# Kernel tuning notes

Hardware: AMD Instinct MI355X
Metric: run time of the kernel (lower is better)

## Reference

```python
"""Hybrid decoder trunk: DEPTH layers, each with parallel head groups (Hymba-style).

Every layer:
  h = RMSNorm_pre(x)
  z = h @ W_in                       (ONE combined projection, columns partitioned)
    attention group : q, k, v          (8 heads x 64, NoPE)
    RWKV-7 group    : r, k, v          (8 heads x 64) + low-rank down-projections
                      for decay w, in-context rate a, output gate g (+ value-residual gate
                      for layers > 0); a per-column token shift (width-2 causal mix)
                      is applied to all RWKV-7 columns
  A = causal LongNet-style dilated sliding-window attention, branches (128,1),(512,4),
      (2048,16), keys gathered by stride, branch outputs combined by their softmax
      denominators; then RMSNorm over the attention group
  R = RWKV-7 time mixing (data-dependent decay, vector-valued in-context-rate state
      update, per-head GroupNorm, bonus term, output gate, value residual to layer 0)
  x = x + RMSNorm_post(concat[A, R] @ W_out)
  x = x + RMSNorm_post(relu(RMSNorm_pre(x) @ W_up)^2 @ W_down)
Input x: (BATCH, SEQ, D_MODEL) float32. Output: (BATCH, SEQ, D_MODEL).
"""
import math
import jax, jax.numpy as jnp
from jax import lax

D_MODEL = 1024
BATCH = 8
SEQ = 4096
DEPTH = 4

HEAD_DIM = 64
D_ATTN = D_MODEL // 2
D_RWKV = D_MODEL - D_ATTN
D_MIX = D_ATTN + D_RWKV
N_ATTN_HEADS = D_ATTN // HEAD_DIM
N_RWKV_HEADS = D_RWKV // HEAD_DIM
DILATED_BRANCHES = ((128, 1), (512, 4), (2048, 16))
Q_BLOCK = 128
LORA_DECAY = 32
LORA_AAA = 32
LORA_MV = 32
LORA_GATE = 96
D_FF = 4 * D_MODEL
NORM_EPS = 1e-6
GN_EPS = 64e-5
N_SHIFT = 3 * D_RWKV + LORA_DECAY + LORA_AAA + LORA_GATE
N_COLS_FIRST = 3 * D_ATTN + N_SHIFT
N_COLS_REST = N_COLS_FIRST + LORA_MV


def _rms_norm(x, g):
    xf = x.astype(jnp.float32)
    y = xf * lax.rsqrt(jnp.mean(xf * xf, axis=-1, keepdims=True) + NORM_EPS)
    return (y * g.astype(jnp.float32)).astype(x.dtype)


def _token_shift(z, mu):
    prev = jnp.pad(z, ((0, 0), (1, 0), (0, 0)))[:, :-1]
    return z + (prev - z) * mu


def _dilated_branch(q, k, v, window, dilation):
    """One (window, dilation) branch. q,k,v: (B,S,H,Dh) float32.
    Query t attends to t, t-d, t-2d, ..., t-window (causal). Keys are gathered by
    stride (phase split t = i*d + r), then a banded block sweep over the sub-sequence.
    Returns running max m (B,S,H), denominator l (B,S,H), numerator acc (B,S,H,Dh)."""
    B, S, H, Dh = q.shape
    L = S // dilation
    K = window // dilation
    qb = math.gcd(L, Q_BLOCK)
    nb = L // qb

    def phase(t):
        return t.reshape(B, L, dilation, H, Dh).transpose(0, 2, 3, 1, 4)

    qs, ks, vs = phase(q), phase(k), phase(v)
    pad = ((0, 0), (0, 0), (0, 0), (K, 0), (0, 0))
    kp, vp = jnp.pad(ks, pad), jnp.pad(vs, pad)
    idx = jnp.arange(nb)[:, None] * qb + jnp.arange(qb + K)[None, :]
    kb = kp[:, :, :, idx, :]
    vb = vp[:, :, :, idx, :]
    qblk = qs.reshape(B, dilation, H, nb, qb, Dh)
    s = jnp.einsum('bdhnqc,bdhnkc->bdhnqk', qblk, kb) * (1.0 / math.sqrt(Dh))
    j = jnp.arange(qb)[:, None]
    m_idx = jnp.arange(qb + K)[None, :]
    dist = j + K - m_idx
    blk = jnp.arange(nb)[:, None, None]
    valid = (dist >= 0) & (dist <= K) & (blk * qb + m_idx - K >= 0)
    s = jnp.where(valid, s, -jnp.inf)
    m = jnp.max(s, axis=-1)
    p = jnp.exp(s - m[..., None])
    l = jnp.sum(p, axis=-1)
    acc = jnp.einsum('bdhnqk,bdhnkc->bdhnqc', p, vb)
    acc = acc.reshape(B, dilation, H, L, Dh).transpose(0, 3, 1, 2, 4).reshape(B, S, H, Dh)
    m = m.reshape(B, dilation, H, L).transpose(0, 3, 1, 2).reshape(B, S, H)
    l = l.reshape(B, dilation, H, L).transpose(0, 3, 1, 2).reshape(B, S, H)
    return m, l, acc


def _dilated_attention(q, k, v):
    B, S, _ = q.shape
    heads = lambda t: t.astype(jnp.float32).reshape(B, S, N_ATTN_HEADS, HEAD_DIM)
    qh, kh, vh = heads(q), heads(k), heads(v)
    outs = [_dilated_branch(qh, kh, vh, w, d) for (w, d) in DILATED_BRANCHES]
    m_all = jnp.maximum(jnp.maximum(outs[0][0], outs[1][0]), outs[2][0])
    num = sum(jnp.exp(m - m_all)[..., None] * acc for (m, l, acc) in outs)
    den = sum(jnp.exp(m - m_all) * l for (m, l, acc) in outs)
    o = num / den[..., None]
    return o.reshape(B, S, D_ATTN).astype(q.dtype)


def _rwkv7_scan(r, w, k, v, kk, b):
    """All (B,S,H,N) float32. State S (B,H,N_v,N_k):
    S_t = S_{t-1} diag(w_t) - (S_{t-1} kk_t)(kk_t*a_t)^T + v_t k_t^T ; y_t = S_t r_t."""
    B, S, H, N = r.shape

    def step(state, inp):
        r_t, w_t, k_t, v_t, kk_t, b_t = inp
        sa = jnp.einsum('bhij,bhj->bhi', state, kk_t)
        state = (state * w_t[:, :, None, :]
                 - sa[..., None] * b_t[:, :, None, :]
                 + v_t[..., None] * k_t[:, :, None, :])
        y = jnp.einsum('bhij,bhj->bhi', state, r_t)
        return state, y

    xs = tuple(jnp.moveaxis(t, 1, 0) for t in (r, w, k, v, kk, b))
    state0 = jnp.zeros((B, H, N, N), jnp.float32)
    _, ys = lax.scan(step, state0, xs)
    return jnp.moveaxis(ys, 0, 1)


def _rwkv7(r, k, v, xw, xa, xg, w0, w_up, a0, a_up, g_up, k_k, k_a, r_k, gn_w, gn_b):
    B, S, _ = r.shape
    H, N = N_RWKV_HEADS, HEAD_DIM
    f32 = jnp.float32
    heads = lambda t: t.astype(f32).reshape(B, S, H, N)
    logw = -jax.nn.softplus(-(w0 + jnp.tanh(xw) @ w_up).astype(f32)) - 0.5
    decay = jnp.exp(-jnp.exp(logw))
    a = jax.nn.sigmoid((a0 + xa @ a_up).astype(f32))
    g = (jax.nn.sigmoid(xg) @ g_up).astype(f32)
    kk = heads(k * k_k)
    kk = kk / jnp.maximum(jnp.sqrt(jnp.sum(kk * kk, axis=-1, keepdims=True)), 1e-12)
    k_mod = k.astype(f32) * (1.0 + (a - 1.0) * k_a.astype(f32))
    rh, kh, vh, ah, wh = heads(r), heads(k_mod), heads(v), heads(a), heads(decay)
    y = _rwkv7_scan(rh, wh, kh, vh, kk, kk * ah)
    mean = jnp.mean(y, axis=-1, keepdims=True)
    var = jnp.mean(jnp.square(y - mean), axis=-1, keepdims=True)
    yn = ((y - mean) * lax.rsqrt(var + GN_EPS)).reshape(B, S, D_RWKV)
    yn = yn * gn_w.astype(f32) + gn_b.astype(f32)
    bonus = jnp.sum(rh * kh * r_k.astype(f32), axis=-1, keepdims=True) * vh
    out = (yn + bonus.reshape(B, S, D_RWKV)) * g
    return out.astype(r.dtype)


def setup_inputs(seed: int = 0) -> dict:
    key = jax.random.key(seed)
    ks = iter(jax.random.split(key, 40))
    f32 = jnp.float32
    nrm = lambda shape, scale: jax.random.normal(next(ks), shape, f32) * scale
    gain = lambda shape: 1.0 + nrm(shape, 0.05)
    L1 = DEPTH - 1
    return {
        "x": nrm((BATCH, SEQ, D_MODEL), 1.0),
        "norm_mix_pre": gain((DEPTH, D_MODEL)),
        "norm_mix_post": gain((DEPTH, D_MODEL)),
        "norm_ffn_pre": gain((DEPTH, D_MODEL)),
        "norm_ffn_post": gain((DEPTH, D_MODEL)),
        "w_in_first": nrm((D_MODEL, N_COLS_FIRST), D_MODEL ** -0.5),
        "w_in_rest": nrm((L1, D_MODEL, N_COLS_REST), D_MODEL ** -0.5),
        "mu_shift": jax.random.uniform(next(ks), (DEPTH, N_SHIFT), f32),
        "mu_shift_mv": jax.random.uniform(next(ks), (L1, LORA_MV), f32),
        "attn_out_gain": gain((DEPTH, D_ATTN)),
        "decay_w0": jax.random.uniform(next(ks), (DEPTH, D_RWKV), f32, -5.0, 0.0),
        "decay_up": nrm((DEPTH, LORA_DECAY, D_RWKV), 0.5 * LORA_DECAY ** -0.5),
        "aaa_a0": nrm((DEPTH, D_RWKV), 0.1),
        "aaa_up": nrm((DEPTH, LORA_AAA, D_RWKV), 0.5 * LORA_AAA ** -0.5),
        "mv_v0": nrm((L1, D_RWKV), 0.5),
        "mv_up": nrm((L1, LORA_MV, D_RWKV), 0.5 * LORA_MV ** -0.5),
        "gate_up": nrm((DEPTH, LORA_GATE, D_RWKV), LORA_GATE ** -0.5),
        "k_k": 0.85 + nrm((DEPTH, D_RWKV), 0.1),
        "k_a": 1.0 + nrm((DEPTH, D_RWKV), 0.1),
        "r_k": nrm((DEPTH, N_RWKV_HEADS, HEAD_DIM), 0.1),
        "gn_w": gain((DEPTH, D_RWKV)),
        "gn_b": nrm((DEPTH, D_RWKV), 0.02),
        "w_out": nrm((DEPTH, D_MIX, D_MODEL), D_MIX ** -0.5),
        "w_ffn_up": nrm((DEPTH, D_MODEL, D_FF), D_MODEL ** -0.5),
        "w_ffn_down": nrm((DEPTH, D_FF, D_MODEL), D_FF ** -0.5),
    }


def reference(x, norm_mix_pre, norm_mix_post, norm_ffn_pre, norm_ffn_post,
              w_in_first, w_in_rest, mu_shift, mu_shift_mv, attn_out_gain,
              decay_w0, decay_up, aaa_a0, aaa_up, mv_v0, mv_up, gate_up,
              k_k, k_a, r_k, gn_w, gn_b, w_out, w_ffn_up, w_ffn_down):
    v_first = None
    o0, o1, o2 = 3 * D_RWKV, 3 * D_RWKV + LORA_DECAY, 3 * D_RWKV + LORA_DECAY + LORA_AAA
    for i in range(DEPTH):
        h = _rms_norm(x, norm_mix_pre[i])
        z = h @ (w_in_first if i == 0 else w_in_rest[i - 1])
        q = z[..., 0:D_ATTN]
        k = z[..., D_ATTN:2 * D_ATTN]
        v = z[..., 2 * D_ATTN:3 * D_ATTN]
        zs = _token_shift(z[..., 3 * D_ATTN:3 * D_ATTN + N_SHIFT], mu_shift[i])
        r_r = zs[..., 0:D_RWKV]
        k_r = zs[..., D_RWKV:2 * D_RWKV]
        v_r = zs[..., 2 * D_RWKV:3 * D_RWKV]
        xw = zs[..., o0:o1]
        xa = zs[..., o1:o2]
        xg = zs[..., o2:N_SHIFT]
        if i == 0:
            v_first = v_r
        else:
            xmv = _token_shift(z[..., N_COLS_FIRST:], mu_shift_mv[i - 1])
            vgate = jax.nn.sigmoid(mv_v0[i - 1] + xmv @ mv_up[i - 1])
            v_r = v_r + (v_first - v_r) * vgate
        attn = _rms_norm(_dilated_attention(q, k, v), attn_out_gain[i])
        rw = _rwkv7(r_r, k_r, v_r, xw, xa, xg, decay_w0[i], decay_up[i], aaa_a0[i],
                    aaa_up[i], gate_up[i], k_k[i], k_a[i], r_k[i], gn_w[i], gn_b[i])
        mixed = jnp.concatenate([attn, rw], axis=-1) @ w_out[i]
        x = x + _rms_norm(mixed, norm_mix_post[i])
        h = _rms_norm(x, norm_ffn_pre[i])
        f = jnp.square(jax.nn.relu(h @ w_ffn_up[i])) @ w_ffn_down[i]
        x = x + _rms_norm(f, norm_ffn_post[i])
    return x
```

## Files before the change

### kernel.hip

```cpp
#include <hip/hip_runtime.h>
#include <hip/hip_cooperative_groups.h>
#include <cstdio>
#include <cstdint>
namespace cg = cooperative_groups;
#ifndef MK_MULTI
#define MK_MULTI 0
#endif
namespace pg8 {
#define PG8_LAS __attribute__((address_space(3)))
typedef unsigned short bf16_t;
typedef short bf16x8 __attribute__((ext_vector_type(8)));
typedef float f32x4 __attribute__((ext_vector_type(4)));
typedef unsigned u32x4 __attribute__((ext_vector_type(4)));
constexpr int BM = 256, BK = 64, HALF = 128, HTB = HALF * BK * 2  , STAGE_BYTES = 8 * HTB, NXCD = 8, WGM = 8;

__host__ __device__ __forceinline__ int lds_byte(int r, int c) { const int st = (r >> 4) * 2 + (c >> 5), rr = r & 15, cc = c & 31, ob = rr * 64 + cc * 2; return st * 1024 + (ob ^ (((ob >> 9) & 1) << 5)); }
__host__ __device__ __forceinline__ void stage_rc(int b, int& R, int& C) { const int st = b / 1024, sb = b % 1024, swz = sb ^ (((sb >> 9) & 1) << 5); R = (st >> 1) * 16 + swz / 64; C = (st & 1) * 32 + (swz % 64) / 2; }
__host__ __device__ __forceinline__ int perm32(int rho) { const int n = rho >> 4, i = rho & 15; return 8 * (i >> 2) + 4 * n + (i & 3); }

struct Unit { int pm, pn; };
struct Gemm { const bf16_t* A; const bf16_t* Bt; int M, N, K; };
struct StaticOrder {
    int nM, nN, nwg, G, c;
    __host__ __device__ void init(int M, int N, int G_, int c_) { nM = M / BM; nN = N / BM; nwg = nM * nN; G = G_; c = c_; }
// ... 36 lines not shown
    for (int i = 0; i < 2; ++i) { int R, C; stage_rc(tid * 16 + i * 8192, R, C); const int Rb = Epi::PERM ? ((R & ~31) + perm32(R & 31)) : R;
        voffA[i] = (unsigned)(R * K + C) * 2u; voffB[i] = (unsigned)(Rb * K + C) * 2u; }
    const size_t kstep = (size_t)(BK * 2);
    const size_t hstep = (size_t)HALF * K * 2;
    const size_t tstep = 2 * hstep;
    const unsigned ldsw = (unsigned)wid * 1024u;
    const int aoff = lds_byte(wr * 64 + fr, fq * 8), boff = lds_byte(wc * 32 + fr, fq * 8);
#define PG8_SA(b, h) (((b) * 2 + (h)) * HTB)
#define PG8_SB(b, h) ((4 + (b) * 2 + (h)) * HTB)
#define PG8_STAGE(bufoff, gbase, voff) do { _Pragma("unroll") for (int _i = 0; _i < 2; ++_i) \
        __builtin_amdgcn_global_load_lds((const unsigned*)((const char*)(gbase) + (voff)[_i]), (PG8_LAS unsigned*)(lds + (bufoff) + ldsw + _i * 8192), 16, 0, 0); } while (0)
#define PG8_LDA(dst, b, h) do { _Pragma("unroll") for (int m = 0; m < 4; ++m) _Pragma("unroll") for (int k = 0; k < 2; ++k) dst[m][k] = *(const PG8_LAS bf16x8*)(lds + PG8_SA(b, h) + aoff + m * 2048 + k * 1024); } while (0)
#define PG8_LDB(dst, b, h) do { _Pragma("unroll") for (int n = 0; n < 2; ++n) _Pragma("unroll") for (int k = 0; k < 2; ++k) dst[n][k] = *(const PG8_LAS bf16x8*)(lds + PG8_SB(b, h) + boff + n * 2048 + k * 1024); } while (0)
#define PG8_MMA(ai, bj, At, Bt) do { __builtin_amdgcn_s_setprio(1); _Pragma("unroll") for (int m = 0; m < 4; ++m) _Pragma("unroll") for (int n = 0; n < 2; ++n) _Pragma("unroll") for (int k = 0; k < 2; ++k) \
        acc[ai][bj][m][n] = __builtin_amdgcn_mfma_f32_16x16x32_bf16(Bt[n][k], At[m][k], acc[ai][bj][m][n], 0, 0, 0); __builtin_amdgcn_s_setprio(0); } while (0)
#define PG8_WAIT_V(n) asm volatile("s_waitcnt vmcnt(" #n ")" ::: "memory")
#define PG8_WAIT_L(n) asm volatile("s_waitcnt lgkmcnt(" #n ")" ::: "memory")
#define PG8_BAR __builtin_amdgcn_s_barrier()
#define PG8_SCHED __builtin_amdgcn_sched_barrier(0)
    Unit cur, nxt; int ui = 0;
    if (!S.next(0, cur)) return;
    f32x4 acc[2][2][4][2];
#pragma unroll
    for (int a = 0; a < 2; ++a)
#pragma unroll
        for (int b = 0; b < 2; ++b)
#pragma unroll
            for (int m = 0; m < 4; ++m)
#pragma unroll
                for (int n = 0; n < 2; ++n) acc[a][b][m][n] = (f32x4){0.f, 0.f, 0.f, 0.f};
    bf16x8 At[4][2], B0[2][2], B1[2][2];
    const char* cA = (const char*)g.A + (size_t)cur.pm * tstep; const char* cB = (const char*)g.Bt + (size_t)cur.pn * tstep;
    S.a_ready(cur);
    if constexpr (SP2) {
        PG8_STAGE(PG8_SB(0, 0), cB, voffB); PG8_STAGE(PG8_SB(0, 1), cB + hstep, voffB); PG8_STAGE(PG8_SA(0, 0), cA, voffA); PG8_STAGE(PG8_SA(0, 1), cA + hstep, voffA);
        if (wr == 1) PG8_BAR;
        PG8_WAIT_V(2); PG8_BAR;
        PG8_STAGE(PG8_SB(1, 0), cB + kstep, voffB); PG8_STAGE(PG8_SA(1, 0), cA + kstep, voffA); PG8_STAGE(PG8_SB(1, 1), cB + hstep + kstep, voffB);
        PG8_WAIT_V(6); PG8_BAR;
    } else {
        PG8_STAGE(PG8_SB(0, 0), cB, voffB); PG8_STAGE(PG8_SA(0, 0), cA, voffA); PG8_STAGE(PG8_SB(0, 1), cB + hstep, voffB); PG8_STAGE(PG8_SA(0, 1), cA + hstep, voffA);
        if (wr == 1) PG8_BAR;
        PG8_WAIT_V(4); PG8_BAR;
        PG8_STAGE(PG8_SB(1, 0), cB + kstep, voffB); PG8_STAGE(PG8_SA(1, 0), cA + kstep, voffA); PG8_STAGE(PG8_SB(1, 1), cB + hstep + kstep, voffB);
        PG8_WAIT_V(6); PG8_BAR;
    }
    for (;;) {
        const bool has_next = S.next(ui + 1, nxt);
        const char* nA = has_next ? (const char*)g.A + (size_t)nxt.pm * tstep : cA; const char* nB = has_next ? (const char*)g.Bt + (size_t)nxt.pn * tstep : cB;
        for (int t = 0; t < nt; t += 2) {
            const bool last = (t == nt - 2);
            const char* a1 = cA + (size_t)(t + 1) * kstep;
            const char* a2 = last ? nA : cA + (size_t)(t + 2) * kstep; const char* b2 = last ? nB : cB + (size_t)(t + 2) * kstep;
            const char* a3 = a2 + kstep; const char* b3 = b2 + kstep;
            if (last && has_next) S.a_ready(nxt);
            if constexpr (SP2) {
            PG8_LDB(B0, 0, 0); PG8_LDB(B1, 0, 1); PG8_SCHED; PG8_LDA(At, 0, 0); PG8_STAGE(PG8_SA(1, 1), a1 + hstep, voffA);
            PG8_WAIT_V(8); PG8_WAIT_L(0); PG8_BAR; PG8_MMA(0, 0, At, B0); PG8_MMA(0, 1, At, B1); PG8_BAR; PG8_SCHED;
            PG8_LDA(At, 0, 1); PG8_STAGE(PG8_SB(0, 0), b2, voffB); PG8_STAGE(PG8_SB(0, 1), b2 + hstep, voffB); PG8_STAGE(PG8_SA(0, 0), a2, voffA);
            PG8_WAIT_V(8); PG8_WAIT_L(0); PG8_BAR; PG8_MMA(1, 0, At, B0); PG8_MMA(1, 1, At, B1); PG8_BAR; PG8_SCHED;
            PG8_LDB(B0, 1, 0); PG8_LDB(B1, 1, 1); PG8_SCHED; PG8_LDA(At, 1, 0); PG8_STAGE(PG8_SA(0, 1), a2 + hstep, voffA);
            PG8_WAIT_V(8); PG8_WAIT_L(0); PG8_BAR; PG8_MMA(0, 0, At, B0); PG8_MMA(0, 1, At, B1); PG8_BAR; PG8_SCHED;
            PG8_LDA(At, 1, 1); PG8_STAGE(PG8_SB(1, 0), b3, voffB); PG8_STAGE(PG8_SB(1, 1), b3 + hstep, voffB); PG8_STAGE(PG8_SA(1, 0), a3, voffA);
            PG8_WAIT_V(8); PG8_WAIT_L(0); PG8_BAR; PG8_MMA(1, 0, At, B0); PG8_MMA(1, 1, At, B1); PG8_BAR; PG8_SCHED;
            } else {
            PG8_LDB(B0, 0, 0); PG8_SCHED; PG8_LDA(At, 0, 0); PG8_STAGE(PG8_SA(1, 1), a1 + hstep, voffA);
            PG8_WAIT_L(8); PG8_BAR; PG8_WAIT_L(0); PG8_MMA(0, 0, At, B0); PG8_BAR; PG8_SCHED;
            PG8_LDB(B1, 0, 1); PG8_STAGE(PG8_SB(0, 0), b2, voffB);
            PG8_BAR; PG8_WAIT_L(0); PG8_MMA(0, 1, At, B1); PG8_BAR;
            PG8_LDA(At, 0, 1); PG8_STAGE(PG8_SA(0, 0), a2, voffA);
            PG8_BAR; PG8_WAIT_L(0); PG8_MMA(1, 0, At, B0); PG8_BAR; PG8_SCHED;
            PG8_STAGE(PG8_SB(0, 1), b2 + hstep, voffB);
            PG8_WAIT_V(6); PG8_BAR; PG8_MMA(1, 1, At, B1); PG8_BAR;
            PG8_LDB(B0, 1, 0); PG8_SCHED; PG8_LDA(At, 1, 0); PG8_STAGE(PG8_SA(0, 1), a2 + hstep, voffA);
            PG8_WAIT_L(8); PG8_BAR; PG8_WAIT_L(0); PG8_MMA(0, 0, At, B0); PG8_BAR; PG8_SCHED;
            PG8_LDB(B1, 1, 1); PG8_STAGE(PG8_SB(1, 0), b3, voffB);
            PG8_BAR; PG8_WAIT_L(0); PG8_MMA(0, 1, At, B1); PG8_BAR;
            PG8_LDA(At, 1, 1); PG8_STAGE(PG8_SA(1, 0), a3, voffA);
            PG8_BAR; PG8_WAIT_L(0); PG8_MMA(1, 0, At, B0); PG8_BAR; PG8_SCHED;
            PG8_STAGE(PG8_SB(1, 1), b3 + hstep, voffB);
            PG8_WAIT_V(6); PG8_BAR; PG8_MMA(1, 1, At, B1); PG8_BAR;
            }
        }
        if constexpr (ALIGN_EPI) { if (wr == 0) PG8_BAR; }
        if constexpr (!Epi::AFTER_DRAIN) { E(acc, cur, wr, wc, fr, fq); S.done(cur); }
        if (!has_next) break;
#pragma unroll
        for (int a = 0; a < 2; ++a)
#pragma unroll
            for (int b = 0; b < 2; ++b)
#pragma unroll
                for (int m = 0; m < 4; ++m)
#pragma unroll
                    for (int n = 0; n < 2; ++n) acc[a][b][m][n] = (f32x4){0.f, 0.f, 0.f, 0.f};
        cur = nxt; cA = nA; cB = nB; ++ui;
        if constexpr (ALIGN_EPI) { if (wr == 1) PG8_BAR; }
    }
    PG8_WAIT_V(0);
    if constexpr (!ALIGN_EPI) { if (wr == 0) PG8_BAR; }
    PG8_BAR;
    if constexpr (Epi::AFTER_DRAIN) { E.fused(acc, cur, wr, wc, fr, fq, lds, wid, lane); S.done(cur); }
#undef PG8_SA
#undef PG8_SB
#undef PG8_STAGE
#undef PG8_LDA
#undef PG8_LDB
#undef PG8_MMA
#undef PG8_WAIT_V
#undef PG8_WAIT_L
#undef PG8_BAR
#undef PG8_SCHED
}
}
constexpr int NB = 8, SEQ = 4096, DM = 1024, NT = NB * SEQ, DEPTH = 4, DFF = 4096;
constexpr int NZ = 3328;
constexpr int ZQ = 0, ZK = 512, ZV = 1024, ZR = 1536, ZKR = 2048, ZVR = 2560, ZXW = 3072, ZMV = 3232;
constexpr size_t MiB = 1u << 20;
constexpr size_t WS_WIN = 1 * MiB, WS_WOUT = 27 * MiB, WS_WUP = 35 * MiB, WS_WDN = 67 * MiB, WS_LT = 99 * MiB;
constexpr size_t WS_XN = 100 * MiB, WS_VF = 164 * MiB, WS_BON = 196 * MiB, WS_BIG = 198 * MiB;
constexpr size_t WS_Z = WS_BIG, WS_YS = 406 * MiB, WS_G = 438 * MiB, WS_VC = 470 * MiB, WS_H = WS_BIG, WS_Y1 = WS_BIG, WS_END = 502 * MiB;
constexpr int LDS_BYTES = 147456;

#define LAS __attribute__((address_space(3)))
typedef unsigned short bf16;
typedef float f32x4 __attribute__((ext_vector_type(4)));
typedef unsigned u32x4 __attribute__((ext_vector_type(4)));
typedef unsigned u32x2 __attribute__((ext_vector_type(2)));
typedef short bf16x8 __attribute__((ext_vector_type(8)));
typedef short s16x4 __attribute__((ext_vector_type(4)));

__device__ __forceinline__ float bf2f(unsigned u) { return __uint_as_float(u << 16); }
__device__ __forceinline__ float bflo(unsigned u) { return __uint_as_float(u << 16); }
__device__ __forceinline__ float bfhi(unsigned u) { return __uint_as_float(u & 0xffff0000u); }
__device__ __forceinline__ unsigned f2bf(float f) { unsigned u = __float_as_uint(f); return (u + 0x7fffu + ((u >> 16) & 1u)) >> 16; }
__device__ __forceinline__ unsigned pk2(float lo, float hi) { return f2bf(lo) | (f2bf(hi) << 16); }
__device__ __forceinline__ float dppf(float v, const int ctrl_sel) {
    int r;
    if (ctrl_sel == 0) r = __builtin_amdgcn_update_dpp(0, __float_as_int(v), 0xB1, 0xF, 0xF, false);
    else if (ctrl_sel == 1) r = __builtin_amdgcn_update_dpp(0, __float_as_int(v), 0x4E, 0xF, 0xF, false);
    else if (ctrl_sel == 2) r = __builtin_amdgcn_update_dpp(0, __float_as_int(v), 0x141, 0xF, 0xF, false);
    else r = __builtin_amdgcn_update_dpp(0, __float_as_int(v), 0x140, 0xF, 0xF, false);
    return __int_as_float(r);
}
__device__ __forceinline__ float rowsum8(float v) { v += dppf(v, 0); v += dppf(v, 1); v += dppf(v, 2); return v; }
__device__ __forceinline__ float rowsum16(float v) { v += dppf(v, 0); v += dppf(v, 1); v += dppf(v, 2); v += dppf(v, 3); return v; }
__device__ __forceinline__ float wave_sum(float v) {
    v = rowsum16(v);
    const int iv = __float_as_int(v);
    return (__int_as_float(__builtin_amdgcn_readlane(iv, 0)) + __int_as_float(__builtin_amdgcn_readlane(iv, 16))) + (__int_as_float(__builtin_amdgcn_readlane(iv, 32)) + __int_as_float(__builtin_amdgcn_readlane(iv, 48)));
}
__device__ __forceinline__ float sigmoidf_(float x) { return 1.0f / (1.0f + __expf(-x)); }

struct Params { const float* in[25]; float* out; unsigned char* ws; int ph_lo, ph_hi; };
#define MK_IDS const int tid = pg8::mk_tid(wave_s), lane = tid & 63, wave = __builtin_amdgcn_readfirstlane(tid >> 6); const int gw = blockIdx.x * 8 + wave; (void)gw; (void)lane

__device__ __forceinline__ void transpose_item(const float* W, int K, int N, bf16* WT, LAS float* scr, int item, int lane) {
    const int nblk = N / 32, kb = item / nblk, nb = item % nblk, k0 = 64 * kb, n0 = 32 * nb;
#pragma unroll 8
    for (int i = 0; i < 32; ++i) { const int kk = 2 * i + (lane >> 5); scr[kk * 33 + (lane & 31)] = W[(size_t)(k0 + kk) * N + n0 + (lane & 31)]; }
    asm volatile("s_waitcnt lgkmcnt(0)" ::: "memory");
    const int c = lane & 7;
#pragma unroll
    for (int j = 0; j < 4; ++j) { const int n = (lane >> 3) + 8 * j; const LAS float* s = scr + (8 * c) * 33 + n;
        u32x4 o; o.x = pk2(s[0 * 33], s[1 * 33]); o.y = pk2(s[2 * 33], s[3 * 33]); o.z = pk2(s[4 * 33], s[5 * 33]); o.w = pk2(s[6 * 33], s[7 * 33]);
        *(u32x4*)(WT + (size_t)(n0 + n) * K + k0 + 8 * c) = o; }
    asm volatile("s_waitcnt lgkmcnt(0)" ::: "memory");
}

__device__ __forceinline__ void prologue(const Params& p, LAS unsigned char* lds, int gw, int NGW, int wave, int lane) {
    unsigned char* ws = p.ws;
    LAS float* scr = (LAS float*)(lds + wave * 16384);
    constexpr int I_IN0 = 16 * 101, I_INR = 16 * 102, I_OUT = 16 * 32, I_UP = 16 * 128, I_DN = 64 * 32;
    constexpr int NITEMS = I_IN0 + 3 * I_INR + 4 * I_OUT + 4 * I_UP + 4 * I_DN;
    for (int it = gw; it < NITEMS; it += NGW) {
        int r = it;
        if (r < I_IN0) { transpose_item(p.in[5], 1024, 3232, (bf16*)(ws + WS_WIN), scr, r, lane); continue; } r -= I_IN0;
        if (r < 3 * I_INR) { const int l = r / I_INR; transpose_item(p.in[6] + (size_t)l * 1024 * 3264, 1024, 3264, (bf16*)(ws + WS_WIN) + (size_t)(l + 1) * NZ * 1024, scr, r % I_INR, lane); continue; } r -= 3 * I_INR;
        if (r < 4 * I_OUT) { const int l = r / I_OUT; transpose_item(p.in[22] + (size_t)l * 1024 * 1024, 1024, 1024, (bf16*)(ws + WS_WOUT) + (size_t)l * 1024 * 1024, scr, r % I_OUT, lane); continue; } r -= 4 * I_OUT;
        if (r < 4 * I_UP) { const int l = r / I_UP; transpose_item(p.in[23] + (size_t)l * 1024 * 4096, 1024, 4096, (bf16*)(ws + WS_WUP) + (size_t)l * 4096 * 1024, scr, r % I_UP, lane); continue; } r -= 4 * I_UP;
        { const int l = r / I_DN; transpose_item(p.in[24] + (size_t)l * 4096 * 1024, 4096, 1024, (bf16*)(ws + WS_WDN) + (size_t)l * 1024 * 4096, scr, r % I_DN, lane); }
    }
    {
        const int gt = gw * 64 + lane, NG = NGW * 64;
        const u32x4 z4 = {0u, 0u, 0u, 0u};
        for (int l = 0; l < 4; ++l) { const int r0 = (l == 0) ? 3232 : 3264; const int nvec = (NZ - r0) * 1024 / 8;
            u32x4* base = (u32x4*)((bf16*)(ws + WS_WIN) + ((size_t)l * NZ + r0) * 1024);
            for (int i = gt; i < nvec; i += NG) base[i] = z4; }
        bf16* LT = (bf16*)(ws + WS_LT);
        for (int i = gt; i < 4 * 512 * 192; i += NG) { const int l = i / (512 * 192), rem = i % (512 * 192), c = rem / 192, m = rem % 192; float v;
            if (m < 32) v = p.in[11][((size_t)l * 32 + m) * 512 + c];
            else if (m < 64) v = p.in[13][((size_t)l * 32 + (m - 32)) * 512 + c];
            else if (m < 160) v = p.in[16][((size_t)l * 96 + (m - 64)) * 512 + c];
            else v = (l > 0) ? p.in[15][((size_t)(l - 1) * 32 + (m - 160)) * 512 + c] : 0.f;
            LT[i] = (bf16)f2bf(v); }
    }
    const float* x = p.in[0]; const float* g = p.in[1]; bf16* XN = (bf16*)(ws + WS_XN);
    for (int row = gw; row < NT; row += NGW) {
        const f32x4* xr = (const f32x4*)(x + (size_t)row * DM) + lane; f32x4* orow = (f32x4*)(p.out + (size_t)row * DM) + lane;
        f32x4 v[4]; float s = 0.f;
#pragma unroll
        for (int j = 0; j < 4; ++j) { v[j] = xr[64 * j]; orow[64 * j] = v[j]; s += (v[j].x * v[j].x + v[j].y * v[j].y) + (v[j].z * v[j].z + v[j].w * v[j].w); }
        const float rstd = 1.0f / sqrtf(wave_sum(s) * (1.0f / DM) + 1e-6f);
        u32x2* o8 = (u32x2*)(XN + (size_t)row * DM) + lane;
#pragma unroll
        for (int j = 0; j < 4; ++j) { const f32x4 gg = ((const f32x4*)g)[lane + 64 * j]; u32x2 w; w.x = pk2(v[j].x * rstd * gg.x, v[j].y * rstd * gg.y); w.y = pk2(v[j].z * rstd * gg.z, v[j].w * rstd * gg.w); o8[64 * j] = w; }
    }
}

__device__ __forceinline__ void norm_phase(const bf16* Y, float* X, bf16* XN, const float* gpost, const float* gnext, int gw, int NGW, int lane) {
    f32x4 gp[4], gn[4];
#pragma unroll
    for (int k = 0; k < 2; ++k)
#pragma unroll
        for (int q = 0; q < 2; ++q) { gp[k * 2 + q] = ((const f32x4*)gpost)[k * 128 + lane * 2 + q]; gn[k * 2 + q] = gnext ? ((const f32x4*)gnext)[k * 128 + lane * 2 + q] : (f32x4){0.f, 0.f, 0.f, 0.f}; }
    int row = gw; if (row >= NT) return;
    u32x4 yw[2]; f32x4 xv[4];
#define NP_LOAD(r, YW, XV) do { const u32x4* yr_ = (const u32x4*)(Y + (size_t)(r) * DM); const f32x4* xr_ = (const f32x4*)(X + (size_t)(r) * DM); \
        YW[0] = yr_[lane]; YW[1] = yr_[64 + lane]; XV[0] = xr_[lane * 2]; XV[1] = xr_[lane * 2 + 1]; XV[2] = xr_[128 + lane * 2]; XV[3] = xr_[128 + lane * 2 + 1]; } while (0)
    NP_LOAD(row, yw, xv);
    while (true) {
        const int nrow = row + NGW; const bool more = nrow < NT;
        u32x4 nyw[2] = {yw[0], yw[1]}; f32x4 nxv[4] = {xv[0], xv[1], xv[2], xv[3]};
        if (more) NP_LOAD(nrow, nyw, nxv);
        float y[16]; float ss = 0.f;
#pragma unroll
        for (int k = 0; k < 2; ++k) { const u32x4 w = yw[k];
            y[k * 8 + 0] = bflo(w.x); y[k * 8 + 1] = bfhi(w.x); y[k * 8 + 2] = bflo(w.y); y[k * 8 + 3] = bfhi(w.y); y[k * 8 + 4] = bflo(w.z); y[k * 8 + 5] = bfhi(w.z); y[k * 8 + 6] = bflo(w.w); y[k * 8 + 7] = bfhi(w.w); }
#pragma unroll
        for (int e = 0; e < 16; ++e) ss += y[e] * y[e];
        const float rstd = 1.0f / sqrtf(wave_sum(ss) * (1.0f / DM) + 1e-6f);
        float xn[16]; float s2 = 0.f; f32x4* xr = (f32x4*)(X + (size_t)row * DM);
#pragma unroll
        for (int k = 0; k < 2; ++k)
#pragma unroll
            for (int q = 0; q < 2; ++q) { f32x4 xx = xv[k * 2 + q]; const f32x4 gg = gp[k * 2 + q];
#pragma unroll
                for (int e = 0; e < 4; ++e) { const float t = xx[e] + y[k * 8 + q * 4 + e] * rstd * gg[e]; xx[e] = t; xn[k * 8 + q * 4 + e] = t; s2 += t * t; }
                xr[k * 128 + lane * 2 + q] = xx; }
        if (gnext) {
            const float r2 = 1.0f / sqrtf(wave_sum(s2) * (1.0f / DM) + 1e-6f);
            u32x4* o = (u32x4*)(XN + (size_t)row * DM);
#pragma unroll
            for (int k = 0; k < 2; ++k) { const f32x4 g0 = gn[k * 2], g1 = gn[k * 2 + 1]; u32x4 w;
                w.x = pk2(xn[k * 8 + 0] * r2 * g0.x, xn[k * 8 + 1] * r2 * g0.y); w.y = pk2(xn[k * 8 + 2] * r2 * g0.z, xn[k * 8 + 3] * r2 * g0.w);
                w.z = pk2(xn[k * 8 + 4] * r2 * g1.x, xn[k * 8 + 5] * r2 * g1.y); w.w = pk2(xn[k * 8 + 6] * r2 * g1.z, xn[k * 8 + 7] * r2 * g1.w);
                o[k * 64 + lane] = w; }
        }
        if (!more) break;
        row = nrow; yw[0] = nyw[0]; yw[1] = nyw[1]; xv[0] = nxv[0]; xv[1] = nxv[1]; xv[2] = nxv[2]; xv[3] = nxv[3];
    }
}

__device__ __forceinline__ void post_phase(bf16* MIX, const bf16* YS, const bf16* GB, const bf16* VC, const float* BON, const float* again, const float* gnw, const float* gnb, int gw, int NGW, int lane) {
    const f32x4 ag0 = ((const f32x4*)again)[lane * 2], ag1 = ((const f32x4*)again)[lane * 2 + 1];
    const f32x4 w0 = ((const f32x4*)gnw)[lane * 2], w1 = ((const f32x4*)gnw)[lane * 2 + 1], b0 = ((const f32x4*)gnb)[lane * 2], b1 = ((const f32x4*)gnb)[lane * 2 + 1];
    const float gwv[8] = {w0.x, w0.y, w0.z, w0.w, w1.x, w1.y, w1.z, w1.w}, gbv[8] = {b0.x, b0.y, b0.z, b0.w, b1.x, b1.y, b1.z, b1.w};
    int row = gw; if (row >= NT) return;
    u32x4 mo, my, mv, mg; float mb;
#define PP_LOAD(r, MO, MY, MV, MG, MB) do { MO = ((const u32x4*)(MIX + (size_t)(r) * DM))[lane]; MY = ((const u32x4*)(YS + (size_t)(r) * 512))[lane]; MV = ((const u32x4*)(VC + (size_t)(r) * 512))[lane]; \
        MG = ((const u32x4*)(GB + (size_t)(r) * 512))[lane]; MB = BON[(size_t)(r) * 8 + (lane >> 3)]; } while (0)
    PP_LOAD(row, mo, my, mv, mg, mb);
    while (true) {
        const int nrow = row + NGW; const bool more = nrow < NT;
        u32x4 no = mo, ny = my, nv = mv, ng = mg; float nb = mb;
        if (more) PP_LOAD(nrow, no, ny, nv, ng, nb);
        u32x4* mrow = (u32x4*)(MIX + (size_t)row * DM);
        {
            const u32x4 w = mo; float o[8] = {bflo(w.x), bfhi(w.x), bflo(w.y), bfhi(w.y), bflo(w.z), bfhi(w.z), bflo(w.w), bfhi(w.w)}; float ss = 0.f;
#pragma unroll
            for (int e = 0; e < 8; ++e) ss += o[e] * o[e];
            const float rstd = 1.0f / sqrtf(wave_sum(ss) * (1.0f / 512.0f) + 1e-6f);
            u32x4 r;
            r.x = pk2(o[0] * rstd * ag0.x, o[1] * rstd * ag0.y); r.y = pk2(o[2] * rstd * ag0.z, o[3] * rstd * ag0.w); r.z = pk2(o[4] * rstd * ag1.x, o[5] * rstd * ag1.y); r.w = pk2(o[6] * rstd * ag1.z, o[7] * rstd * ag1.w);
            mrow[lane] = r;
        }
        {
            const u32x4 w = my; float y[8] = {bflo(w.x), bfhi(w.x), bflo(w.y), bfhi(w.y), bflo(w.z), bfhi(w.z), bflo(w.w), bfhi(w.w)};
            float s1 = 0.f;
#pragma unroll
            for (int e = 0; e < 8; ++e) s1 += y[e];
            s1 = rowsum8(s1);
            const float mean = s1 * (1.0f / 64.0f); float s2 = 0.f;
#pragma unroll
            for (int e = 0; e < 8; ++e) { y[e] -= mean; s2 += y[e] * y[e]; }
            s2 = rowsum8(s2);
            const float rs = 1.0f / sqrtf(s2 * (1.0f / 64.0f) + 64e-5f);
            const u32x4 vw = mv, gw4 = mg;
            const float v[8] = {bflo(vw.x), bfhi(vw.x), bflo(vw.y), bfhi(vw.y), bflo(vw.z), bfhi(vw.z), bflo(vw.w), bfhi(vw.w)};
            const float g[8] = {bflo(gw4.x), bfhi(gw4.x), bflo(gw4.y), bfhi(gw4.y), bflo(gw4.z), bfhi(gw4.z), bflo(gw4.w), bfhi(gw4.w)};
            const float bon = mb;
            float o[8];
#pragma unroll
            for (int e = 0; e < 8; ++e) o[e] = (y[e] * rs * gwv[e] + gbv[e] + bon * v[e]) * g[e];
            u32x4 r; r.x = pk2(o[0], o[1]); r.y = pk2(o[2], o[3]); r.z = pk2(o[4], o[5]); r.w = pk2(o[6], o[7]);
            mrow[64 + lane] = r;
        }
        if (!more) break;
        row = nrow; mo = no; my = ny; mv = nv; mg = ng; mb = nb;
    }
}

__device__ __forceinline__ void attn_unit(LAS unsigned char* lds, const bf16* Z, bf16* MIX, int unit, int wave, int lane) {
    const int b = unit >> 4, t0 = (unit & 15) * 256;
    LAS float* ACC = (LAS float*)lds;
    LAS float* ML = (LAS float*)(lds + 256 * 68 * 4);
    LAS unsigned char* VST = lds + 256 * 68 * 4 + 2048 + wave * 4096;
// ... 145 lines not shown
#pragma unroll
            for (int t = 0; t < TC; ++t) {
                ScanVec nx; if (t + 1 < TC) nx = scan_load(buf, t + 1, j0, irow); else nx = cur;
                f32x2 d = S0 * LO2(cur.k0); d = S1 * HI2(cur.k0) + d; d = S2 * LO2(cur.k1) + d; d = S3 * HI2(cur.k1) + d;
                float sa = rowsum8(d.x + d.y);
                const f32x2 v2 = {cur.v, cur.v}, sa2 = {sa, sa};
                S0 = S0 * LO2(cur.w0) + (v2 * LO2(cur.x0) - sa2 * LO2(cur.b0)); S1 = S1 * HI2(cur.w0) + (v2 * HI2(cur.x0) - sa2 * HI2(cur.b0));
                S2 = S2 * LO2(cur.w1) + (v2 * LO2(cur.x1) - sa2 * LO2(cur.b1)); S3 = S3 * HI2(cur.w1) + (v2 * HI2(cur.x1) - sa2 * HI2(cur.b1));
                f32x2 e = S0 * LO2(cur.r0); e = S1 * HI2(cur.r0) + e; e = S2 * LO2(cur.r1) + e; e = S3 * HI2(cur.r1) + e;
                const float y = rowsum8(e.x + e.y);
                ykeep = (q == (t & 7)) ? y : ykeep;
                if ((t & 7) == 7) YS[(rowbase + tch + (t & ~7) + q) * 512 + h * 64 + irow] = (bf16)f2bf(ykeep);
                cur = nx;
            }
            __syncthreads();
        }
    } else {
        const int pw = wave - 4, s = lane >> 3, q = lane & 7, li = lane & 15, quad = lane >> 4;
        LAS unsigned char* ACT = lds + SC_ACT + pw * 8 * ACT_PITCH; LAS float* INV = (LAS float*)(lds + SC_INV) + pw * 8;
        const LAS float* CT = (const LAS float*)(lds + SC_CT);
        u32x2 pc[12], pp[12]; u32x4 pvf[2];
        pvf[0] = (u32x4){0u, 0u, 0u, 0u}; pvf[1] = pvf[0];
#define PR_OFF(k) ((k) < 2 ? (ZR - ZKR) + (k) * 32 : (k) < 4 ? ((k) - 2) * 32 : (k) < 6 ? (ZVR - ZKR) + ((k) - 4) * 32 : ((k) - 6) * 32)
#define PR_ISSUE(tchv) do { const int tg = (tchv) + pw * 8 + s; const int tgp = tg > 0 ? tg - 1 : 0; \
        const bf16* c1 = Z + (rowbase + tg) * NZ + ZKR + h * 64 + q * 4; const bf16* c2 = Z + (rowbase + tg) * NZ + ZXW + q * 4; \
        const bf16* p1 = Z + (rowbase + tgp) * NZ + ZKR + h * 64 + q * 4; const bf16* p2 = Z + (rowbase + tgp) * NZ + ZXW + q * 4; \
        asm volatile("" : "+v"(c1), "+v"(c2), "+v"(p1), "+v"(p2)); \
        _Pragma("unroll") for (int k = 0; k < 12; ++k) { pc[k] = *(const __attribute__((address_space(1))) u32x2*)((k < 6 ? c1 : c2) + PR_OFF(k)); pp[k] = *(const __attribute__((address_space(1))) u32x2*)((k < 6 ? p1 : p2) + PR_OFF(k)); } \
        if (layer > 0) { pvf[0] = *(const u32x4*)(VF + (rowbase + (tchv) + pw * 8 + s) * 512 + h * 64 + q * 8); } } while (0)
        PR_ISSUE(0);
#pragma unroll 1
        for (int c = 0; c <= NCH; ++c) {
            if (c < NCH) {
                const int tch = c * TC;
                LAS unsigned char* buf = lds + (c & 1) * SB_STRIDE;
                LAS float* RS = (LAS float*)(buf + SC_RS); LAS float* WW = (LAS float*)(buf + SC_WW); LAS float* KS = (LAS float*)(buf + SC_KS); LAS float* KK = (LAS float*)(buf + SC_KK);
                LAS float* BV = (LAS float*)(buf + SC_BV); LAS float* VS = (LAS float*)(buf + SC_VS);
                const u32x4 cvf0 = pvf[0];
                const float pz = (tch + pw * 8 + s > 0) ? 1.0f : 0.0f;
                const int trow = pw * 8 + s;
#pragma unroll
                for (int k = 0; k < 12; ++k) {
                    const u32x2 cw = pc[k], pw2 = pp[k];
                    const f32x4 m4 = *(const LAS f32x4*)(MU + (k * 8 + q) * 4);
                    const float c0 = bflo(cw.x), c1 = bfhi(cw.x), c2 = bflo(cw.y), c3 = bfhi(cw.y), p0 = bflo(pw2.x) * pz, p1 = bfhi(pw2.x) * pz, p2 = bflo(pw2.y) * pz, p3 = bfhi(pw2.y) * pz;
                    f32x4 v = {c0 + (p0 - c0) * m4.x, c1 + (p1 - c1) * m4.y, c2 + (p2 - c2) * m4.z, c3 + (p3 - c3) * m4.w};
                    if (k < 2) *(LAS f32x4*)(RS + trow * 64 + (k * 8 + q) * 4) = v;
                    else if (k < 4) *(LAS f32x4*)(KS + trow * 64 + ((k - 2) * 8 + q) * 4) = v;
                    else if (k < 6) *(LAS f32x4*)(VS + trow * 64 + ((k - 4) * 8 + q) * 4) = v;
                    else {
                        const int ac = ((k - 6) * 8 + q) * 4;
                        if (k == 6) {
#pragma unroll
                            for (int e = 0; e < 4; ++e) v[e] = 1.0f - 2.0f * __builtin_amdgcn_rcpf(1.0f + __expf(2.0f * v[e])); }
                        else if (k >= 8 && k <= 10) {
#pragma unroll
                            for (int e = 0; e < 4; ++e) v[e] = __builtin_amdgcn_rcpf(1.0f + __expf(-v[e])); }
                        u32x2 w; w.x = pk2(v.x, v.y); w.y = pk2(v.z, v.w); *(LAS u32x2*)(ACT + s * ACT_PITCH + ac * 2) = w; }
                }
                if (c + 1 < NCH) PR_ISSUE(tch + TC);
                asm volatile("s_waitcnt lgkmcnt(0)" ::: "memory");
                { const f32x4 ka = *(const LAS f32x4*)(KS + trow * 64 + q * 8), kb = *(const LAS f32x4*)(KS + trow * 64 + q * 8 + 4); const f32x4 kc0 = *(const LAS f32x4*)(CT + 3 * 64 + q * 8), kc1 = *(const LAS f32x4*)(CT + 3 * 64 + q * 8 + 4); const float kkl[8] = {kc0.x, kc0.y, kc0.z, kc0.w, kc1.x, kc1.y, kc1.z, kc1.w};
                  float ss = ((ka.x * kkl[0]) * (ka.x * kkl[0]) + (ka.y * kkl[1]) * (ka.y * kkl[1])) + ((ka.z * kkl[2]) * (ka.z * kkl[2]) + (ka.w * kkl[3]) * (ka.w * kkl[3]));
                  ss += ((kb.x * kkl[4]) * (kb.x * kkl[4]) + (kb.y * kkl[5]) * (kb.y * kkl[5])) + ((kb.z * kkl[6]) * (kb.z * kkl[6]) + (kb.w * kkl[7]) * (kb.w * kkl[7]));
                  ss = rowsum8(ss);
                  if (q == 0) INV[s] = 1.0f / fmaxf(sqrtf(ss), 1e-12f); }
                asm volatile("s_waitcnt lgkmcnt(0)" ::: "memory");
                {
                    bf16x8 Af[6];
#pragma unroll
                    for (int ks = 0; ks < 6; ++ks) Af[ks] = *(const LAS bf16x8*)(ACT + (li & 7) * ACT_PITCH + ks * 64 + quad * 16);
                    asm volatile("s_waitcnt lgkmcnt(0)" ::: "memory");
                    LAS float* GT = (LAS float*)ACT;
                    const int lbase = (pw * 8 + (quad & 1) * 4) * 64 + li;
#pragma unroll
                    for (int ct = 0; ct < 4; ++ct) {
                        bf16x8 Bf[6];
#pragma unroll
                        for (int ks = 0; ks < 6; ++ks) Bf[ks] = *(const LAS bf16x8*)(LTS + (ct * 16 + li) * ACT_PITCH + ks * 64 + quad * 16);
                        const f32x4 z4 = {0.f, 0.f, 0.f, 0.f};
                        const f32x4 LW = __builtin_amdgcn_mfma_f32_16x16x32_bf16(Af[0], Bf[0], z4, 0, 0, 0);
                        const f32x4 AA = __builtin_amdgcn_mfma_f32_16x16x32_bf16(Af[1], Bf[1], z4, 0, 0, 0);
                        f32x4 G = __builtin_amdgcn_mfma_f32_16x16x32_bf16(Af[2], Bf[2], z4, 0, 0, 0);
                        G = __builtin_amdgcn_mfma_f32_16x16x32_bf16(Af[3], Bf[3], G, 0, 0, 0);
                        G = __builtin_amdgcn_mfma_f32_16x16x32_bf16(Af[4], Bf[4], G, 0, 0, 0);
                        const f32x4 VG = __builtin_amdgcn_mfma_f32_16x16x32_bf16(Af[5], Bf[5], z4, 0, 0, 0);
                        if (quad < 2) {
#pragma unroll
                            for (int j = 0; j < 4; ++j) { const int lo = lbase + j * 64 + ct * 16; WW[lo] = LW[j]; KK[lo] = AA[j]; BV[lo] = VG[j]; GT[((quad & 1) * 4 + j) * 64 + ct * 16 + li] = G[j]; }
                        }
                    }
                }
                asm volatile("s_waitcnt lgkmcnt(0)" ::: "memory");
                {
                    const LAS float* GT = (const LAS float*)ACT;
                    const int lo8 = trow * 64 + q * 8; const size_t go8 = (rowbase + tch + trow) * 512 + h * 64 + q * 8;
                    float r[8], k[8], v[8], lw[8], aa[8], vg[8], g[8], c_w0[8], c_a0[8], c_v0[8], c_kk[8], c_ka[8], c_rk[8];
#define LD8(dst, ptr) do { const f32x4 _a = *(const LAS f32x4*)(ptr), _b = *(const LAS f32x4*)((ptr) + 4); dst[0] = _a.x; dst[1] = _a.y; dst[2] = _a.z; dst[3] = _a.w; dst[4] = _b.x; dst[5] = _b.y; dst[6] = _b.z; dst[7] = _b.w; } while (0)
                    LD8(r, RS + lo8); LD8(k, KS + lo8); LD8(v, VS + lo8); LD8(lw, WW + lo8); LD8(aa, KK + lo8); LD8(vg, BV + lo8); LD8(g, GT + s * 64 + q * 8);
                    LD8(c_w0, CT + q * 8); LD8(c_a0, CT + 64 + q * 8); LD8(c_v0, CT + 128 + q * 8); LD8(c_kk, CT + 192 + q * 8); LD8(c_ka, CT + 256 + q * 8); LD8(c_rk, CT + 320 + q * 8);
                    const float invn = INV[s];
                    float vf[8];
                    { const u32x4 cv = cvf0; vf[0] = bflo(cv.x); vf[1] = bfhi(cv.x); vf[2] = bflo(cv.y); vf[3] = bfhi(cv.y); vf[4] = bflo(cv.z); vf[5] = bfhi(cv.z); vf[6] = bflo(cv.w); vf[7] = bfhi(cv.w); }
                    float ow[8], okm[8], okk[8], obv[8]; float bp = 0.f;
#pragma unroll
                    for (int e = 0; e < 8; ++e) {
                        const float sg = __builtin_amdgcn_rcpf(1.0f + __expf(-(c_w0[e] + lw[e])));
                        ow[e] = __expf(-0.6065306597126334f * sg);
                        const float a = __builtin_amdgcn_rcpf(1.0f + __expf(-(c_a0[e] + aa[e])));
                        okk[e] = k[e] * c_kk[e] * invn; okm[e] = k[e] * (1.0f + (a - 1.0f) * c_ka[e]); obv[e] = okk[e] * a;
                        if (layer > 0) { const float vgs = __builtin_amdgcn_rcpf(1.0f + __expf(-(c_v0[e] + vg[e]))); v[e] = v[e] + (vf[e] - v[e]) * vgs; }
                        bp += r[e] * okm[e] * c_rk[e];
                    }
#define ST8(ptr, src) do { *(LAS f32x4*)(ptr) = (f32x4){src[0], src[1], src[2], src[3]}; *(LAS f32x4*)((ptr) + 4) = (f32x4){src[4], src[5], src[6], src[7]}; } while (0)
                    ST8(WW + lo8, ow); ST8(KS + lo8, okm); ST8(KK + lo8, okk); ST8(BV + lo8, obv); ST8(VS + lo8, v);
                    bp = rowsum8(bp);
                    if (hf == 0) {
                        u32x4 gv, vv; gv.x = pk2(g[0], g[1]); gv.y = pk2(g[2], g[3]); gv.z = pk2(g[4], g[5]); gv.w = pk2(g[6], g[7]);
                        vv.x = pk2(v[0], v[1]); vv.y = pk2(v[2], v[3]); vv.z = pk2(v[4], v[5]); vv.w = pk2(v[6], v[7]);
                        *(u32x4*)(GB + go8) = gv; *(u32x4*)(VC + go8) = vv; if (layer == 0) *(u32x4*)(VF + go8) = vv;
                        if (q == 0) BON[(rowbase + tch + trow) * 8 + h] = bp;
                    }
                }
            }
            __syncthreads();
        }
    }
}

#ifdef MK_GEMM_TWICE
#define GEMM_AGAIN __syncthreads(); pg8::gemm_phase<decltype(E), pg8::StaticOrder, true, true>(lds, g, S, E, wave_s)
#else
#define GEMM_AGAIN
#endif
#ifdef MK_ATTN_TWICE
#define ATTN_CALL2 attn_unit(lds, Zb, XN, u - 128, wave, lane)
#else
#define ATTN_CALL2
#endif
#ifndef MK_NO_SCAN
#define SCAN_CALL scan_unit(lds, p, l, u, tid, wave, lane)
#else
#define SCAN_CALL
#endif
#ifndef MK_NO_ATTN
#define ATTN_CALL attn_unit(lds, Zb, XN, u - 128, wave, lane)
#else
#define ATTN_CALL
#endif
__global__ void __launch_bounds__(512, 2) mk_fwd(Params p) {
    extern __shared__ __attribute__((aligned(16))) unsigned char lds_raw[];
    LAS unsigned char* lds = (LAS unsigned char*)lds_raw;
    cg::grid_group grid = cg::this_grid();
    const int G = gridDim.x, NGW = G * 8;
    const int wave_s = __builtin_amdgcn_readfirstlane(threadIdx.x >> 6);
    unsigned char* ws = p.ws;
    bf16* XN = (bf16*)(ws + WS_XN); bf16* Zb = (bf16*)(ws + WS_Z); bf16* Hb = (bf16*)(ws + WS_H); bf16* Y1 = (bf16*)(ws + WS_Y1);
    int ph = 0;
#define PH_ON (ph >= p.ph_lo && ph < p.ph_hi)
#define PH_END do { if (ph + 1 < p.ph_hi) grid.sync(); } while (0)
    if (PH_ON) { MK_IDS; prologue(p, lds, gw, NGW, wave, lane); PH_END; } ++ph;
#pragma unroll 1
    for (int l = 0; l < DEPTH; ++l) {
        if (PH_ON) { pg8::Gemm g{XN, (const bf16*)(ws + WS_WIN) + (size_t)l * NZ * 1024, NT, NZ, 1024}; pg8::StaticOrder S; S.init(NT, NZ, G, (int)blockIdx.x);
            pg8::EpiAct<0> E{Zb, NZ}; pg8::gemm_phase<pg8::EpiAct<0>, pg8::StaticOrder, true, true>(lds, g, S, E, wave_s); GEMM_AGAIN; PH_END; } ++ph;
        if (PH_ON) { MK_IDS;
            for (int u = blockIdx.x; u < 128; u += G) { SCAN_CALL; __syncthreads(); }
            for (int u = (blockIdx.x >= 128 ? blockIdx.x : blockIdx.x + ((127 - blockIdx.x) / G + 1) * G); u < 256; u += G) { ATTN_CALL; __syncthreads(); ATTN_CALL2; __syncthreads(); }
#ifdef MK_P2_TWICE
            __syncthreads();
            for (int u = blockIdx.x; u < 128; u += G) { SCAN_CALL; __syncthreads(); }
            for (int u = (blockIdx.x >= 128 ? blockIdx.x : blockIdx.x + ((127 - blockIdx.x) / G + 1) * G); u < 256; u += G) { ATTN_CALL; __syncthreads(); ATTN_CALL2; __syncthreads(); }
#endif
            PH_END; } ++ph;
        if (PH_ON) { MK_IDS; post_phase(XN, (const bf16*)(ws + WS_YS), (const bf16*)(ws + WS_G), (const bf16*)(ws + WS_VC), (const float*)(ws + WS_BON), p.in[9] + l * 512, p.in[20] + l * 512, p.in[21] + l * 512, gw, NGW, lane); PH_END; } ++ph;
        if (PH_ON) { pg8::Gemm g{XN, (const bf16*)(ws + WS_WOUT) + (size_t)l * 1024 * 1024, NT, 1024, 1024}; pg8::StaticOrder S; S.init(NT, 1024, G, (int)blockIdx.x);
            pg8::EpiAct<0> E{Y1, 1024}; pg8::gemm_phase<pg8::EpiAct<0>, pg8::StaticOrder, true, true>(lds, g, S, E, wave_s); GEMM_AGAIN; PH_END; } ++ph;
        if (PH_ON) { MK_IDS; norm_phase(Y1, p.out, XN, p.in[2] + l * 1024, p.in[3] + l * 1024, gw, NGW, lane); PH_END; } ++ph;
        if (PH_ON) { pg8::Gemm g{XN, (const bf16*)(ws + WS_WUP) + (size_t)l * 4096 * 1024, NT, DFF, 1024}; pg8::StaticOrder S; S.init(NT, DFF, G, (int)blockIdx.x);
            pg8::EpiAct<1> E{Hb, DFF}; pg8::gemm_phase<pg8::EpiAct<1>, pg8::StaticOrder, true, true>(lds, g, S, E, wave_s); GEMM_AGAIN; PH_END; } ++ph;
        if (PH_ON) { pg8::Gemm g{Hb, (const bf16*)(ws + WS_WDN) + (size_t)l * 1024 * 4096, NT, 1024, DFF}; pg8::StaticOrder S; S.init(NT, 1024, G, (int)blockIdx.x);
            pg8::EpiAct<0> E{XN, 1024}; pg8::gemm_phase<pg8::EpiAct<0>, pg8::StaticOrder, true, true>(lds, g, S, E, wave_s); GEMM_AGAIN; PH_END; } ++ph;
        if (PH_ON) { MK_IDS; norm_phase(XN, p.out, XN, p.in[4] + l * 1024, (l + 1 < DEPTH) ? p.in[1] + (l + 1) * 1024 : nullptr, gw, NGW, lane); PH_END; } ++ph;
    }
}
constexpr int N_PHASES = 1 + 8 * DEPTH;

extern "C" void kernel_launch(void* const* d_in, const int* in_sizes, int n_in, void* d_out, int out_size, void* d_ws, size_t ws_size, hipStream_t stream) {
    static int grid = 0;
    if (grid == 0) {
        if (n_in != 25 || out_size != NT * DM || ws_size < WS_END) { fprintf(stderr, "kernel_launch: unexpected sizes n_in=%d out=%d ws=%zu\n", n_in, out_size, ws_size); grid = -1; return; }
        int dev = 0, cus = 0, per_cu = 0;
        hipGetDevice(&dev); hipDeviceGetAttribute(&cus, hipDeviceAttributeMultiprocessorCount, dev);
        if (hipFuncSetAttribute((const void*)mk_fwd, hipFuncAttributeMaxDynamicSharedMemorySize, LDS_BYTES) != hipSuccess) { fprintf(stderr, "kernel_launch: hipFuncSetAttribute failed\n"); grid = -1; return; }
        if (hipOccupancyMaxActiveBlocksPerMultiprocessor(&per_cu, (const void*)mk_fwd, 512, LDS_BYTES) != hipSuccess || per_cu < 1) { fprintf(stderr, "kernel_launch: occupancy query gave %d\n", per_cu); per_cu = 1; }
        (void)hipGetLastError();
        grid = cus * per_cu;
        fprintf(stderr, "kernel_launch: grid %d (cus %d x %d)\n", grid, cus, per_cu);
    }
    if (grid < 0) return;
    Params p{};
    for (int i = 0; i < 25; ++i) p.in[i] = (const float*)d_in[i];
    p.out = (float*)d_out; p.ws = (unsigned char*)d_ws;
#if MK_MULTI
    for (int ph = 0; ph < N_PHASES; ++ph) { p.ph_lo = ph; p.ph_hi = ph + 1; int reps = 1;
#ifdef MK_REP_P2
        if (ph >= 1 && ((ph - 1) % 8) == 1) reps = 2;
#endif
#ifdef MK_REP_P0
        if (ph == 0) reps = 2;
#endif
        for (int r = 0; r < reps; ++r) hipLaunchKernelGGL(mk_fwd, dim3(grid), dim3(512), LDS_BYTES, stream, p); }
#else
    p.ph_lo = 0; p.ph_hi = N_PHASES;
    void* args[] = {&p};
    hipError_t e = hipLaunchCooperativeKernel((const void*)mk_fwd, dim3(grid), dim3(512), args, LDS_BYTES, stream);
    if (e != hipSuccess) fprintf(stderr, "kernel_launch: cooperative launch failed: %s (grid %d)\n", hipGetErrorString(e), grid);
#endif
}
```

Baseline: 7.505 ms.

## Replace cooperative grid.sync with hierarchical per-XCD atomic barrier

Swaps cooperative-groups grid.sync for a custom two-level barrier between phases after the first. Workgroups first arrive on a counter for their own XCD, then one leader per XCD arrives on a top-level counter, with relaxed atomics, fences and s_sleep spin loops. The aim is lower cross-die synchronisation cost across the roughly 33 phase boundaries. It adds a memset of the barrier words on every launch, timeout escape paths, and correctness risk if the barrier words overlap workspace data or the per-XCD counts are read before every block has posted.

```diff
diff --git a/kernel.hip b/kernel.hip
--- a/kernel.hip
+++ b/kernel.hip
@@ -212,6 +212,75 @@
 __device__ __forceinline__ float sigmoidf_(float x) { return 1.0f / (1.0f + __expf(-x)); }
 
 struct Params { const float* in[25]; float* out; unsigned char* ws; int ph_lo, ph_hi; };
+#define RLX_AGENT __ATOMIC_RELAXED, __HIP_MEMORY_SCOPE_AGENT
+#define XB_TMO      128
+#define XB_XCNT(j)  (256  + 64 * (j))
+#define XB_XSUB(j)  (1280 + 64 * (j))
+#define XB_XGEN(j)  (2304 + 64 * (j))
+#define XB_TOP      3328
+#define XB_TOPGEN   3392
+#define XCD_BAR_WORDS 3456
+#define XB_SPIN_CAP (1u << 18)
+
+__device__ __forceinline__ unsigned xb_ld(unsigned* p)              { return __hip_atomic_load(p, __ATOMIC_RELAXED, __HIP_MEMORY_SCOPE_AGENT); }
+__device__ __forceinline__ unsigned xb_add(unsigned* p, unsigned v) { return __hip_atomic_fetch_add(p, v, __ATOMIC_RELAXED, __HIP_MEMORY_SCOPE_AGENT); }
+__device__ __forceinline__ unsigned xb_xcc_id() { return (unsigned)__builtin_amdgcn_s_getreg((3 << 11) | 20) & 0xFu; }
+#define XB_SPIN(cond, bar) do { unsigned _sp = 0; while (cond) { __builtin_amdgcn_s_sleep(1); \
+    if ((++_sp & 255u) == 0u) { if (xb_ld(&(bar)[XB_TMO])) break; if (_sp > XB_SPIN_CAP) { atomicAdd(&(bar)[XB_TMO], 1u); break; } } } } while (0)
+
+struct XcdBarrier {
+    unsigned* bar; unsigned x;
+    volatile LAS unsigned* st;
+};
+
+__device__ __forceinline__ XcdBarrier xcd_barrier_post(unsigned* bar, volatile LAS unsigned* st) {
+    XcdBarrier b; b.bar = bar; b.x = xb_xcc_id(); b.st = st;
+    if (threadIdx.x == 0) (void)xb_add(&bar[XB_XCNT(b.x)], 1u);
+    return b;
+}
+__device__ __forceinline__ void xcd_barrier_complete(unsigned* bar, unsigned x, unsigned& nloc, unsigned& nx) {
+    const unsigned G = gridDim.x * gridDim.y * gridDim.z;
+    unsigned sum, cnt, mine, sp = 0u;
+    for (;;) {
+        sum = 0u; cnt = 0u; mine = 0u;
+#pragma unroll
+        for (unsigned j = 0; j < 16; ++j) { const unsigned c = xb_ld(&bar[XB_XCNT(j)]); sum += c; cnt += (c > 0u) ? 1u : 0u; mine = (j == x) ? c : mine; }
+        if (sum == G) break;
+        __builtin_amdgcn_s_sleep(1);
+        if ((++sp & 255u) == 0u) { if (xb_ld(&bar[XB_TMO])) break; if (sp > XB_SPIN_CAP) { atomicAdd(&bar[XB_TMO], 1u); break; } }
+    }
+    nloc = mine > 0u ? mine : 1u; nx = cnt > 0u ? cnt : 1u;
+}
+
+__device__ __forceinline__ void xcd_barrier(const XcdBarrier& b) {
+    asm volatile("s_waitcnt vmcnt(0)" ::: "memory");
+    __syncthreads();
+    if (threadIdx.x == 0) {
+        unsigned* bar = b.bar;
+        __builtin_amdgcn_s_waitcnt(0);
+        unsigned nloc = b.st[0], nx = b.st[1];
+        if (nloc == 0u) { xcd_barrier_complete(bar, b.x, nloc, nx); b.st[0] = nloc; b.st[1] = nx; }
+        const unsigned old = xb_add(&bar[XB_XSUB(b.x)], 1u);
+        const unsigned gen = old / nloc;
+        if (old + 1u == (gen + 1u) * nloc) {
+            __builtin_amdgcn_fence(__ATOMIC_RELEASE, "agent");
+            asm volatile("s_waitcnt vmcnt(0)" ::: "memory");
+            const unsigned og = xb_add(&bar[XB_TOP], 1u);
+            const unsigned tg = og / nx;
+            if (og + 1u == (tg + 1u) * nx) xb_add(&bar[XB_TOPGEN], 1u);
+            else XB_SPIN(xb_ld(&bar[XB_TOPGEN]) == tg, bar);
+            __builtin_amdgcn_fence(__ATOMIC_ACQUIRE, "agent");
+            xb_add(&bar[XB_XGEN(b.x)], 1u);
+            asm volatile("s_waitcnt vmcnt(0)" ::: "memory");
+        } else {
+            XB_SPIN(xb_ld(&bar[XB_XGEN(b.x)]) == gen, bar);
+            __builtin_amdgcn_fence(__ATOMIC_ACQUIRE, "agent");
+            asm volatile("s_waitcnt vmcnt(0)" ::: "memory");
+        }
+    }
+    __syncthreads();
+}
+
 #define MK_IDS const int tid = pg8::mk_tid(wave_s), lane = tid & 63, wave = __builtin_amdgcn_readfirstlane(tid >> 6); const int gw = blockIdx.x * 8 + wave; (void)gw; (void)lane
 
 __device__ __forceinline__ void transpose_item(const float* W, int K, int N, bf16* WT, LAS float* scr, int item, int lane) {
@@ -663,13 +732,16 @@
     extern __shared__ __attribute__((aligned(16))) unsigned char lds_raw[];
     LAS unsigned char* lds = (LAS unsigned char*)lds_raw;
     cg::grid_group grid = cg::this_grid();
+    { volatile LAS unsigned* st0 = (volatile LAS unsigned*)(lds + LDS_BYTES - 64); if (threadIdx.x < 2) st0[threadIdx.x] = 0u; }
+    __syncthreads();
+    XcdBarrier xbar = xcd_barrier_post((unsigned*)p.ws, (volatile LAS unsigned*)(lds + LDS_BYTES - 64));
     const int G = gridDim.x, NGW = G * 8;
     const int wave_s = __builtin_amdgcn_readfirstlane(threadIdx.x >> 6);
     unsigned char* ws = p.ws;
     bf16* XN = (bf16*)(ws + WS_XN); bf16* Zb = (bf16*)(ws + WS_Z); bf16* Hb = (bf16*)(ws + WS_H); bf16* Y1 = (bf16*)(ws + WS_Y1);
     int ph = 0;
 #define PH_ON (ph >= p.ph_lo && ph < p.ph_hi)
-#define PH_END do { if (ph + 1 < p.ph_hi) grid.sync(); } while (0)
+#define PH_END do { if (ph + 1 < p.ph_hi) { if (ph == 0) grid.sync(); else xcd_barrier(xbar); } } while (0)
     if (PH_ON) { MK_IDS; prologue(p, lds, gw, NGW, wave, lane); PH_END; } ++ph;
 #pragma unroll 1
     for (int l = 0; l < DEPTH; ++l) {
@@ -710,6 +782,7 @@
         fprintf(stderr, "kernel_launch: grid %d (cus %d x %d)\n", grid, cus, per_cu);
     }
     if (grid < 0) return;
+    if (hipMemsetAsync(d_ws, 0, 16384, stream) != hipSuccess) { fprintf(stderr, "kernel_launch: memset of barrier words failed\n"); return; }
     Params p{};
     for (int i = 0; i < 25; ++i) p.in[i] = (const float*)d_in[i];
     p.out = (float*)d_out; p.ws = (unsigned char*)d_ws;
```

After: 7.040 ms. 6.2% less time.
